# Optimization experiments

Measured on AMD Instinct MI355X. Metric: run time of the kernel, lower is better.

Reference implementation:

```python
"""Two-layer hybrid decoder trunk with interleaved token mixers and adaLN conditioning.

Layer 0: adaLN-RMSNorm -> mLSTM matrix memory (chunkwise-parallel, stabilised) -> gated residual
         adaLN-RMSNorm -> squared-ReLU MLP -> gated residual
Layer 1: adaLN-RMSNorm -> Griffin recurrent block (conv4 + RG-LRU, GeLU gate branch) -> gated residual
         adaLN-RMSNorm -> squared-ReLU MLP -> gated residual
Final RMSNorm with learned gain.

Inputs:  x (BATCH, SEQ, D_MODEL) float32, c (BATCH, D_MODEL) float32, per-layer weights.
Output:  (BATCH, SEQ, D_MODEL).
"""
import jax, jax.numpy as jnp
from jax import lax

D_MODEL = 2048
BATCH = 4
SEQ = 4096
DEPTH = 2

N_MIXERS = 2
N_LAYERS_A = (DEPTH + 1) // 2
N_LAYERS_B = DEPTH // 2

H_A = 8
QK_W = D_MODEL // 2
V_W = D_MODEL
DQK = QK_W // H_A
DV = V_W // H_A
CHUNK = 128
IN_A = 2 * QK_W + 2 * V_W + 2 * H_A

D_RNN = D_MODEL
N_BLOCKS = 8
BLOCK_W = D_RNN // N_BLOCKS
CONV_W = 4
RG_C = 8.0

D_FF = 4 * D_MODEL

EPS = 1e-6


def rms_norm(x):
    xf = x.astype(jnp.float32)
    return (xf * lax.rsqrt(jnp.mean(xf * xf, axis=-1, keepdims=True) + EPS)).astype(x.dtype)


def ada_modulate(x, c, w, b):
    mod = jax.nn.silu(c) @ w + b
    shift, scale, gate = jnp.split(mod, 3, axis=-1)
    h = rms_norm(x) * (1.0 + scale[:, None, :]) + shift[:, None, :]
    return h, gate[:, None, :]


def mlstm_chunkwise(q, k, v, li, lf):
    B, H, S, _ = q.shape
    nc = S // CHUNK

    def chunks(t):
        return jnp.moveaxis(t.reshape(B, H, nc, CHUNK, *t.shape[3:]), 2, 0)

    tri = jnp.tril(jnp.ones((CHUNK, CHUNK), dtype=bool))

    def step(carry, xs):
        C, n, m = carry
        qc, kc, vc, lic, lfc = xs
        b = jnp.cumsum(lfc, axis=-1)
        d = b[..., :, None] - b[..., None, :] + lic[..., None, :]
        d = jnp.where(tri, d, -jnp.inf)
        inter = b + m[..., None]
        m_t = jnp.maximum(inter, jnp.max(d, axis=-1))
        w_inter = jnp.exp(inter - m_t)
        p = jnp.exp(d - m_t[..., None]) * jnp.einsum("bhtd,bhsd->bhts", qc, kc)
        num = (w_inter[..., None] * jnp.einsum("bhtd,bhde->bhte", qc, C)
               + jnp.einsum("bhts,bhse->bhte", p, vc))
        den = w_inter * jnp.einsum("bhtd,bhd->bht", qc, n) + jnp.sum(p, axis=-1)
        h = num / jnp.maximum(jnp.abs(den), jnp.exp(-m_t))[..., None]
        b_last = b[..., -1]
        g = b_last[..., None] - b + lic
        m_new = jnp.maximum(b_last + m, jnp.max(g, axis=-1))
        wk = jnp.exp(g - m_new[..., None])
        decay = jnp.exp(b_last + m - m_new)
        C_new = decay[..., None, None] * C + jnp.einsum("bhs,bhsd,bhse->bhde", wk, kc, vc)
        n_new = decay[..., None] * n + jnp.einsum("bhs,bhsd->bhd", wk, kc)
        return (C_new, n_new, m_new), h

    init = (jnp.zeros((B, H, DQK, DV), jnp.float32),
            jnp.zeros((B, H, DQK), jnp.float32),
            jnp.zeros((B, H), jnp.float32))
    _, hs = lax.scan(step, init, (chunks(q), chunks(k), chunks(v), chunks(li), chunks(lf)))
    return jnp.moveaxis(hs, 0, 2).reshape(B, H, S, DV)


def mlstm_mixer(h, w_in, b_gate, norm_g, w_out):
    B, S, _ = h.shape
    proj = h @ w_in
    q, k, v, o, ig, fg = jnp.split(
        proj, [QK_W, 2 * QK_W, 2 * QK_W + V_W, 2 * QK_W + 2 * V_W, 2 * QK_W + 2 * V_W + H_A], axis=-1)
    q = q.reshape(B, S, H_A, DQK).transpose(0, 2, 1, 3).astype(jnp.float32) * (DQK ** -0.5)
    k = k.reshape(B, S, H_A, DQK).transpose(0, 2, 1, 3).astype(jnp.float32)
    v = v.reshape(B, S, H_A, DV).transpose(0, 2, 1, 3).astype(jnp.float32)
    li = (ig.astype(jnp.float32) + b_gate[0].astype(jnp.float32)).transpose(0, 2, 1)
    lf = jax.nn.log_sigmoid(fg.astype(jnp.float32) + b_gate[1].astype(jnp.float32)).transpose(0, 2, 1)
    hh = mlstm_chunkwise(q, k, v, li, lf).transpose(0, 2, 1, 3)
    hh = hh * lax.rsqrt(jnp.mean(hh * hh, axis=-1, keepdims=True) + EPS)
    hh = hh.reshape(B, S, V_W) * norm_g.astype(jnp.float32)
    return (hh.astype(h.dtype) * jax.nn.sigmoid(o)) @ w_out


def _lin_combine(e1, e2):
    a1, b1 = e1
    a2, b2 = e2
    return a1 * a2, a2 * b1 + b2


def rglru_mixer(h, w_in, conv_w, conv_b, w_ra, b_ra, w_ri, b_ri, lam, w_out):
    B, S, _ = h.shape
    xb, gb = jnp.split(h @ w_in, 2, axis=-1)
    xb = lax.conv_general_dilated(
        xb, conv_w[:, None, :], window_strides=(1,), padding=[(CONV_W - 1, 0)],
        dimension_numbers=("NWC", "WIO", "NWC"), feature_group_count=D_RNN) + conv_b
    xf = xb.astype(jnp.float32)
    xblk = xf.reshape(B, S, N_BLOCKS, BLOCK_W)
    r = jax.nn.sigmoid(jnp.einsum("bsnc,ncd->bsnd", xblk, w_ra.astype(jnp.float32)).reshape(B, S, D_RNN)
                       + b_ra.astype(jnp.float32))
    i = jax.nn.sigmoid(jnp.einsum("bsnc,ncd->bsnd", xblk, w_ri.astype(jnp.float32)).reshape(B, S, D_RNN)
                       + b_ri.astype(jnp.float32))
    log_a = -RG_C * r * jax.nn.softplus(-lam.astype(jnp.float32))
    a = jnp.exp(log_a)
    u = jnp.sqrt(-jnp.expm1(2.0 * log_a)) * (i * xf)
    _, hs = lax.associative_scan(_lin_combine, (a, u), axis=1)
    y = hs.astype(h.dtype) * jax.nn.gelu(gb)
    return y @ w_out


def sq_relu_mlp(h, w1, w2):
    return jnp.square(jax.nn.relu(h @ w1)) @ w2


def setup_inputs(seed: int = 0) -> dict:
    key = jax.random.key(seed)
    ks = jax.random.split(key, 20)
    f32 = jnp.float32
    nrm = lambda k, shape, scale: jax.random.normal(k, shape, f32) * scale
    s_rg = jax.random.uniform(ks[16], (N_LAYERS_B, D_RNN), f32, 0.9, 0.999) ** (1.0 / RG_C)
    return {
        "x": nrm(ks[0], (BATCH, SEQ, D_MODEL), 1.0),
        "c": nrm(ks[1], (BATCH, D_MODEL), 1.0),
        "ada_w": nrm(ks[2], (DEPTH, 2, D_MODEL, 3 * D_MODEL), 0.5 * D_MODEL ** -0.5),
        "ada_b": nrm(ks[3], (DEPTH, 2, 3 * D_MODEL), 0.02),
        "a_w_in": nrm(ks[4], (N_LAYERS_A, D_MODEL, IN_A), D_MODEL ** -0.5),
        "a_b_gate": jnp.stack([
            nrm(ks[5], (N_LAYERS_A, H_A), 0.1),
            3.0 + 3.0 * jax.random.uniform(ks[6], (N_LAYERS_A, H_A), f32)], axis=1),
        "a_norm_g": 1.0 + nrm(ks[7], (N_LAYERS_A, V_W), 0.02),
        "a_w_out": nrm(ks[8], (N_LAYERS_A, V_W, D_MODEL), V_W ** -0.5),
        "b_w_in": nrm(ks[9], (N_LAYERS_B, D_MODEL, 2 * D_RNN), D_MODEL ** -0.5),
        "b_conv_w": nrm(ks[10], (N_LAYERS_B, CONV_W, D_RNN), CONV_W ** -0.5),
        "b_conv_b": nrm(ks[11], (N_LAYERS_B, D_RNN), 0.02),
        "b_w_ra": nrm(ks[12], (N_LAYERS_B, N_BLOCKS, BLOCK_W, BLOCK_W), BLOCK_W ** -0.5),
        "b_b_ra": nrm(ks[13], (N_LAYERS_B, D_RNN), 0.02),
        "b_w_ri": nrm(ks[14], (N_LAYERS_B, N_BLOCKS, BLOCK_W, BLOCK_W), BLOCK_W ** -0.5),
        "b_b_ri": nrm(ks[15], (N_LAYERS_B, D_RNN), 0.02),
        "b_lam": jnp.log(s_rg / (1.0 - s_rg)),
        "b_w_out": nrm(ks[17], (N_LAYERS_B, D_RNN, D_MODEL), D_RNN ** -0.5),
        "mlp_w1": nrm(ks[18], (DEPTH, D_MODEL, D_FF), D_MODEL ** -0.5),
        "mlp_w2": nrm(ks[19], (DEPTH, D_FF, D_MODEL), D_FF ** -0.5),
        "final_g": 1.0 + nrm(jax.random.fold_in(key, 99), (D_MODEL,), 0.02),
    }


def reference(x, c, ada_w, ada_b, a_w_in, a_b_gate, a_norm_g, a_w_out,
              b_w_in, b_conv_w, b_conv_b, b_w_ra, b_b_ra, b_w_ri, b_b_ri, b_lam, b_w_out,
              mlp_w1, mlp_w2, final_g):
    for layer in range(DEPTH):
        slot = layer // N_MIXERS
        h, gate = ada_modulate(x, c, ada_w[layer, 0], ada_b[layer, 0])
        if layer % N_MIXERS == 0:
            y = mlstm_mixer(h, a_w_in[slot], a_b_gate[slot], a_norm_g[slot], a_w_out[slot])
        else:
            y = rglru_mixer(h, b_w_in[slot], b_conv_w[slot], b_conv_b[slot], b_w_ra[slot], b_b_ra[slot],
                            b_w_ri[slot], b_b_ri[slot], b_lam[slot], b_w_out[slot])
        x = x + gate * y
        h, gate = ada_modulate(x, c, ada_w[layer, 1], ada_b[layer, 1])
        x = x + gate * sq_relu_mlp(h, mlp_w1[layer], mlp_w2[layer])
    return rms_norm(x) * final_g
```

## Files before the change

### kernel.hip

```cpp
#include <hip/hip_runtime.h>
#include <hip/hip_cooperative_groups.h>
#include <cstdio>
namespace cg = cooperative_groups;

#define LAS __attribute__((address_space(3)))
typedef unsigned short bf16_t;
typedef short bf16x8 __attribute__((ext_vector_type(8)));
typedef float f32x4 __attribute__((ext_vector_type(4)));
typedef float f32x2 __attribute__((ext_vector_type(2)));
typedef unsigned u32x4 __attribute__((ext_vector_type(4)));
typedef unsigned u32x2 __attribute__((ext_vector_type(2)));

constexpr int DM = 2048, NBATCH = 4, SEQ = 4096, MTOK = NBATCH * SEQ, DFF = 8192;
constexpr int NH = 8, DQK = 128, DV = 256, CH = 128, NCHUNK = SEQ / CH, INA = 6160;
constexpr int SCH = 32, SCL = SEQ / SCH;
constexpr float EPS = 1e-6f;

constexpr size_t OFF_MOD = 0;
constexpr size_t SZ_MOD = 4ull * 4 * 6144 * 4;
constexpr size_t OFF_BAR = OFF_MOD + SZ_MOD;
constexpr size_t SZ_BAR = 3456 * 4;
constexpr size_t OFF_MOD64 = OFF_BAR + 16384;
constexpr size_t SZ_MOD64 = 4ull * 4 * 6144 * 8;
constexpr size_t OFF_CNT = OFF_MOD64 + SZ_MOD64;
// ... 7 lines not shown
constexpr size_t OFF_W = 8ull << 20;
static_assert(OFF_XCH + 4 * SZ_XCH1 <= OFF_W, "ctl region");
constexpr size_t OFF_W_AIN = OFF_W;
constexpr size_t OFF_W_AOUT = OFF_W_AIN + 6144ull * 2048 * 2;
constexpr size_t OFF_W_BIN = OFF_W_AOUT + 2048ull * 2048 * 2;
constexpr size_t OFF_W_BOUT = OFF_W_BIN + 4096ull * 2048 * 2;
constexpr size_t OFF_W_GATE = OFF_W_BOUT + 2048ull * 2048 * 2;
constexpr size_t OFF_W_1 = OFF_W_GATE + 4096ull * 256 * 2;
constexpr size_t OFF_W_2 = OFF_W_1 + 2ull * 8192 * 2048 * 2;
constexpr size_t OFF_XR = OFF_W_2 + 2ull * 8192 * 2048 * 2;
constexpr size_t OFF_SCR = OFF_XR + (size_t)MTOK * DM * 4;
constexpr size_t SZ_ROWB = (size_t)MTOK * DM * 2;
constexpr size_t S0_HB = OFF_SCR, S0_Q = S0_HB + SZ_ROWB, S0_K = S0_Q + SZ_ROWB / 2, S0_KT = S0_K + SZ_ROWB / 2, S0_VT = S0_KT + SZ_ROWB / 2,
                 S0_O = S0_VT + SZ_ROWB, S0_HH = S0_O + SZ_ROWB, S0_END = S0_HH + 2 * SZ_ROWB, S0_AB = S0_HB;
constexpr size_t SM_U = OFF_SCR + SZ_ROWB, SM_HB = OFF_SCR + 5 * SZ_ROWB;
constexpr size_t S1_HB = OFF_SCR, S1_XB = S1_HB + SZ_ROWB, S1_GB = S1_XB + SZ_ROWB, S1_XC = S1_GB + SZ_ROWB, S1_A = S1_HB, S1_AB = S1_XC;
constexpr size_t WS_NEED = S0_END;

constexpr int L_XB = 148864;
constexpr int LDS_BYTES = L_XB + 64;

typedef __bf16 bf16x2_t __attribute__((ext_vector_type(2)));
__device__ __forceinline__ unsigned cvt_pk_bf16(float lo, float hi) { const bf16x2_t r = __builtin_convertvector((f32x2){lo, hi}, bf16x2_t); return __builtin_bit_cast(unsigned, r); }
__device__ __forceinline__ float bf_lo(unsigned w) { return __uint_as_float(w << 16); }
__device__ __forceinline__ float bf_hi(unsigned w) { return __uint_as_float(w & 0xffff0000u); }
__device__ __forceinline__ float wave_sum(float v) {
#pragma unroll
    for (int o = 1; o < 64; o <<= 1) v += __shfl_xor(v, o);
    return v;
}
__device__ __forceinline__ float sigmoidf_(float x) { return 1.0f / (1.0f + __expf(-x)); }
// ... 82 lines not shown
        const long L = (long)i * G + c; if (L >= nwg) return false;
        int wgid = (int)L; { const int q = nwg / NXCD, r = nwg % NXCD, xcd = wgid % NXCD, off = wgid / NXCD; wgid = (xcd < r ? xcd * (q + 1) : r * (q + 1) + (xcd - r) * q) + off; }
        const int nig = WGM * nN, gid = wgid / nig, fm = gid * WGM, gsz = (nM - fm) < WGM ? (nM - fm) : WGM;
        u.pm = fm + ((wgid % nig) % gsz); u.pn = (wgid % nig) / gsz; return true;
    }
};

template <class Epi>
__device__ __forceinline__ void gemm_phase(LAS unsigned char* lds, const bf16_t* A, int lda, const bf16_t* Bt, int ldb, int M, int N, int K, int asel, const Epi& E, const int fixed_round = -1) {
    const int tid = opaque_tid(), wid = __builtin_amdgcn_readfirstlane(tid >> 6), lane = tid & 63, wr = wid >> 2, wc = wid & 3, fr = lane & 15, fq = lane >> 4;
    const int nt = K / BK;
    constexpr bool NOSWAP = Epi::NOSWAP;
    StaticOrder S; S.init(M, N, gridDim.x, blockIdx.x);
    unsigned voffA[2], voffB[2];
#pragma unroll
    for (int i = 0; i < 2; ++i) { int R, C; stage_rc(tid * 16 + i * 8192, R, C); const int Rb = (int)Epi::PERM == 2 ? (64 * (R >> 5) + perm32(R & 31)) : (Epi::PERM ? ((R & ~31) + perm32(R & 31)) : R);
        voffA[i] = (unsigned)(R * lda + C) * 2u; voffB[i] = (unsigned)(Rb * ldb + C) * 2u; }
    const size_t kstep = (size_t)(BK * 2);
    const size_t hstepA = (size_t)HALF * lda * 2, hstepB = (size_t)((int)Epi::PERM == 2 ? 32 : HALF) * ldb * 2;
    const size_t tstepA = 2 * hstepA, tstepB = (size_t)BM * ldb * 2;
    const unsigned ldsw = (unsigned)wid * 1024u;
    const int aoff = lds_byte(wr * 64 + fr, fq * 8), boff = lds_byte(wc * 32 + fr, fq * 8);
#define PG8_SA(b, h) (((b) * 2 + (h)) * HTB)
#define PG8_SB(b, h) ((4 + (b) * 2 + (h)) * HTB)
#define PG8_STAGE(bufoff, gbase, voff) do { _Pragma("unroll") for (int _i = 0; _i < 2; ++_i) \
        __builtin_amdgcn_global_load_lds((const unsigned*)((const char*)(gbase) + (voff)[_i]), (LAS unsigned*)(lds + (bufoff) + ldsw + _i * 8192), 16, 0, 0); } while (0)
#define PG8_LDA(dst, b, h) do { _Pragma("unroll") for (int m = 0; m < 4; ++m) _Pragma("unroll") for (int k = 0; k < 2; ++k) dst[m][k] = *(const LAS bf16x8*)(lds + PG8_SA(b, h) + aoff + m * 2048 + k * 1024); } while (0)
#define PG8_LDB(dst, b, h) do { _Pragma("unroll") for (int n = 0; n < 2; ++n) _Pragma("unroll") for (int k = 0; k < 2; ++k) dst[n][k] = *(const LAS bf16x8*)(lds + PG8_SB(b, h) + boff + n * 2048 + k * 1024); } while (0)
#define PG8_MMA(ai, bj, At, Bt_) do { __builtin_amdgcn_s_setprio(1); _Pragma("unroll") for (int m = 0; m < 4; ++m) _Pragma("unroll") for (int n = 0; n < 2; ++n) _Pragma("unroll") for (int k = 0; k < 2; ++k) \
        acc[ai][bj][m][n] = NOSWAP ? __builtin_amdgcn_mfma_f32_16x16x32_bf16(At[m][k], Bt_[n][k], acc[ai][bj][m][n], 0, 0, 0) : __builtin_amdgcn_mfma_f32_16x16x32_bf16(Bt_[n][k], At[m][k], acc[ai][bj][m][n], 0, 0, 0); __builtin_amdgcn_s_setprio(0); } while (0)
#define PG8_WAIT_V(n) asm volatile("s_waitcnt vmcnt(" #n ")" ::: "memory")
#define PG8_WAIT_L(n) asm volatile("s_waitcnt lgkmcnt(" #n ")" ::: "memory")
#define PG8_BAR __builtin_amdgcn_s_barrier()
#define PG8_SCHED __builtin_amdgcn_sched_barrier(0)
#define PG8_ABASE(u_) ((const char*)A + (size_t)(u_).pm * tstepA + (asel ? (size_t)((u_).pn >> 1) * 512 : (size_t)0))
// ... 62 lines not shown
#undef PG8_STAGE
#undef PG8_LDA
#undef PG8_LDB
#undef PG8_MMA
#undef PG8_WAIT_V
#undef PG8_WAIT_L
#undef PG8_BAR
#undef PG8_SCHED
#undef PG8_ABASE
}

typedef f32x4 AccT[2][2][4][2];

template <bool IN_F32>
struct EpiResid {
    static constexpr int PERM = 2; static constexpr bool NOSWAP = false, AFTER_DRAIN = false;
    const void* Xin; bf16_t* Xout; const float* gate;
    __device__ __forceinline__ void operator()(const AccT& acc, const Unit& u, int wr, int wc, int fr, int fq) const {
        const int row0 = u.pm * BM + wr * 64 + fr, col0 = u.pn * BM + wc * 64 + 8 * fq;
        const float* g = gate + (u.pm >> 4) * 6144 + col0;
        f32x4 gv[2][2];
#pragma unroll
        for (int bj = 0; bj < 2; ++bj)
#pragma unroll
            for (int n = 0; n < 2; ++n) gv[bj][n] = *(const f32x4*)(g + bj * 32 + n * 4);
#pragma unroll
        for (int ai = 0; ai < 2; ++ai) {
            f32x4 xin[4][2][2];
#pragma unroll
            for (int m = 0; m < 4; ++m) { const size_t off = (size_t)(row0 + ai * HALF + m * 16) * DM + col0;
#pragma unroll
                for (int bj = 0; bj < 2; ++bj) {
                    if (IN_F32) { xin[m][bj][0] = *(const f32x4*)((const float*)Xin + off + bj * 32); xin[m][bj][1] = *(const f32x4*)((const float*)Xin + off + bj * 32 + 4); }
                    else { const u32x4 w = *(const u32x4*)((const bf16_t*)Xin + off + bj * 32);
                        xin[m][bj][0] = (f32x4){bf_lo(w.x), bf_hi(w.x), bf_lo(w.y), bf_hi(w.y)}; xin[m][bj][1] = (f32x4){bf_lo(w.z), bf_hi(w.z), bf_lo(w.w), bf_hi(w.w)}; } } }
            asm volatile("" ::: "memory");
#pragma unroll
            for (int m = 0; m < 4; ++m) { const size_t off = (size_t)(row0 + ai * HALF + m * 16) * DM + col0;
#pragma unroll
                for (int bj = 0; bj < 2; ++bj) { const f32x4 v0 = xin[m][bj][0] + gv[bj][0] * acc[ai][bj][m][0], v1 = xin[m][bj][1] + gv[bj][1] * acc[ai][bj][m][1];
                    u32x4 w; w.x = cvt_pk_bf16(v0[0], v0[1]); w.y = cvt_pk_bf16(v0[2], v0[3]); w.z = cvt_pk_bf16(v1[0], v1[1]); w.w = cvt_pk_bf16(v1[2], v1[3]);
                    *(u32x4*)(Xout + off + bj * 32) = w; } }
            asm volatile("" ::: "memory");
        }
    }
};
template <bool IN_F32, bool FINAL>
struct EpiResidNorm {
    static constexpr int PERM = 2; static constexpr bool NOSWAP = false, AFTER_DRAIN = true;
    const void* Xin; bf16_t* Xout; const float* gate; const float* modn; bf16_t* H; const float* fg; float* OUT; unsigned* X; unsigned* cnt;
    __device__ __forceinline__ void fused(AccT& acc, const Unit& u, int wr, int wc, int fr, int fq, LAS unsigned char* lds) const {
        const int tid = opaque_tid(), wid = tid >> 6, lane = tid & 63;
        const int row0 = u.pm * BM + wr * 64 + fr, col0 = u.pn * BM + wc * 64 + 8 * fq, bb = u.pm >> 4;
        LAS float* P = (LAS float*)lds; LAS float* Ssh = (LAS float*)(lds + 8192);
        {
            const float* g = gate + bb * 6144 + col0;
            f32x4 gv[2][2];
#pragma unroll
            for (int bj = 0; bj < 2; ++bj)
#pragma unroll
                for (int n = 0; n < 2; ++n) gv[bj][n] = *(const f32x4*)(g + bj * 32 + n * 4);
#pragma unroll
            for (int ai = 0; ai < 2; ++ai) {
                f32x4 xin[4][2][2];
#pragma unroll
                for (int m = 0; m < 4; ++m) { const size_t off = (size_t)(row0 + ai * HALF + m * 16) * DM + col0;
#pragma unroll
                    for (int bj = 0; bj < 2; ++bj) {
                        if (IN_F32) { xin[m][bj][0] = *(const f32x4*)((const float*)Xin + off + bj * 32); xin[m][bj][1] = *(const f32x4*)((const float*)Xin + off + bj * 32 + 4); }
                        else { const u32x4 w = *(const u32x4*)((const bf16_t*)Xin + off + bj * 32);
                            xin[m][bj][0] = (f32x4){bf_lo(w.x), bf_hi(w.x), bf_lo(w.y), bf_hi(w.y)}; xin[m][bj][1] = (f32x4){bf_lo(w.z), bf_hi(w.z), bf_lo(w.w), bf_hi(w.w)}; } } }
                asm volatile("" ::: "memory");
#pragma unroll
                for (int m = 0; m < 4; ++m) { const size_t off = (size_t)(row0 + ai * HALF + m * 16) * DM + col0;
#pragma unroll
                    for (int bj = 0; bj < 2; ++bj) { const f32x4 v0 = xin[m][bj][0] + gv[bj][0] * acc[ai][bj][m][0], v1 = xin[m][bj][1] + gv[bj][1] * acc[ai][bj][m][1];
                        u32x4 w; w.x = cvt_pk_bf16(v0[0], v0[1]); w.y = cvt_pk_bf16(v0[2], v0[3]); w.z = cvt_pk_bf16(v1[0], v1[1]); w.w = cvt_pk_bf16(v1[2], v1[3]);
                        if (!FINAL) *(u32x4*)(Xout + off + bj * 32) = w;
                        acc[ai][bj][m][0] = (f32x4){bf_lo(w.x), bf_hi(w.x), bf_lo(w.y), bf_hi(w.y)}; acc[ai][bj][m][1] = (f32x4){bf_lo(w.z), bf_hi(w.z), bf_lo(w.w), bf_hi(w.w)}; } }
                asm volatile("" ::: "memory");
            }
        }
#pragma unroll
        for (int ai = 0; ai < 2; ++ai)
#pragma unroll
            for (int m = 0; m < 4; ++m) { float sq = 0.f;
#pragma unroll
                for (int bj = 0; bj < 2; ++bj)
#pragma unroll
                    for (int n = 0; n < 2; ++n) { const f32x4 x = acc[ai][bj][m][n]; sq += (x[0] * x[0] + x[1] * x[1]) + (x[2] * x[2] + x[3] * x[3]); }
                sq += __shfl_xor(sq, 16); sq += __shfl_xor(sq, 32);
                if (fq == 0) P[(ai * HALF + wr * 64 + m * 16 + fr) * 4 + wc] = sq; }
        WG_BARRIER_LDS();
// ... 3 lines not shown
        if (tid < 256 && lane == 0) __hip_atomic_fetch_add(cnt + 64 * u.pm, 1u, __ATOMIC_RELAXED, __HIP_MEMORY_SCOPE_AGENT);
        if (wid == 0) { unsigned spins = 0;
            while ((unsigned)__builtin_amdgcn_readfirstlane((int)__hip_atomic_load(cnt + 64 * u.pm, __ATOMIC_RELAXED, __HIP_MEMORY_SCOPE_AGENT)) < 32u) { __builtin_amdgcn_s_sleep(1); if (++spins > (1u << 22)) break; }
            __builtin_amdgcn_fence(__ATOMIC_ACQUIRE, "agent");
            asm volatile("s_waitcnt vmcnt(0)" ::: "memory"); }
        WG_BARRIER();
        if (tid < 256) { const unsigned* xp = X + ((size_t)u.pm * 256 + tid) * 8; float t = 0.f;
#pragma unroll
            for (int q = 0; q < 8; ++q) t += __uint_as_float(__hip_atomic_load(xp + q, __ATOMIC_RELAXED, __HIP_MEMORY_SCOPE_AGENT));
            Ssh[tid] = rsqrtf(t * (1.0f / DM) + EPS); }
        WG_BARRIER();
        f32x4 c0[2][2], c1[2][2];
#pragma unroll
        for (int bj = 0; bj < 2; ++bj)
#pragma unroll
            for (int n = 0; n < 2; ++n) { const int col = col0 + bj * 32 + n * 4;
                if (FINAL) { c0[bj][n] = *(const f32x4*)(fg + col); c1[bj][n] = (f32x4){0.f, 0.f, 0.f, 0.f}; }
                else { c0[bj][n] = *(const f32x4*)(modn + bb * 6144 + DM + col) + 1.0f; c1[bj][n] = *(const f32x4*)(modn + bb * 6144 + col); } }
#pragma unroll
        for (int ai = 0; ai < 2; ++ai)
#pragma unroll
            for (int m = 0; m < 4; ++m) { const int rl = ai * HALF + wr * 64 + m * 16 + fr; const float rstd = Ssh[rl]; const size_t off = (size_t)(row0 + ai * HALF + m * 16) * DM + col0;
#pragma unroll
                for (int bj = 0; bj < 2; ++bj) { const f32x4 o0 = acc[ai][bj][m][0] * rstd * c0[bj][0] + c1[bj][0], o1 = acc[ai][bj][m][1] * rstd * c0[bj][1] + c1[bj][1];
                    if (FINAL) { *(f32x4*)(OUT + off + bj * 32) = o0; *(f32x4*)(OUT + off + bj * 32 + 4) = o1; }
                    else { u32x4 w; w.x = cvt_pk_bf16(o0[0], o0[1]); w.y = cvt_pk_bf16(o0[2], o0[3]); w.z = cvt_pk_bf16(o1[0], o1[1]); w.w = cvt_pk_bf16(o1[2], o1[3]);
                        *(u32x4*)(H + off + bj * 32) = w; } } }
        WG_BARRIER_LDS();
    }
};
struct EpiSqRelu {
    static constexpr int PERM = 2; static constexpr bool NOSWAP = false, AFTER_DRAIN = false;
    bf16_t* O;
    __device__ __forceinline__ void operator()(const AccT& acc, const Unit& u, int wr, int wc, int fr, int fq) const {
        const int row0 = u.pm * BM + wr * 64 + fr, col0 = u.pn * BM + wc * 64 + 8 * fq;
#pragma unroll
        for (int ai = 0; ai < 2; ++ai)
#pragma unroll
            for (int m = 0; m < 4; ++m) { bf16_t* rowp = O + (size_t)(row0 + ai * HALF + m * 16) * DFF + col0;
#pragma unroll
                for (int bj = 0; bj < 2; ++bj) { f32x4 v0 = acc[ai][bj][m][0], v1 = acc[ai][bj][m][1];
#pragma unroll
                    for (int j = 0; j < 4; ++j) { float a = fmaxf(v0[j], 0.f), b = fmaxf(v1[j], 0.f); v0[j] = a * a; v1[j] = b * b; }
                    u32x4 w; w.x = cvt_pk_bf16(v0[0], v0[1]); w.y = cvt_pk_bf16(v0[2], v0[3]); w.z = cvt_pk_bf16(v1[0], v1[1]); w.w = cvt_pk_bf16(v1[2], v1[3]);
                    *(u32x4*)(rowp + bj * 32) = w; } }
    }
};
struct EpiProj {
    static constexpr int PERM = 2; static constexpr bool NOSWAP = false, AFTER_DRAIN = false;
    bf16_t *Q, *Kn, *KT, *VT, *O; int pn_off;
    __device__ __forceinline__ void operator()(const AccT& acc, const Unit& u, int wr, int wc, int fr, int fq) const {
        const int row0 = u.pm * BM + wr * 64 + fr;
        const int pn = u.pn + pn_off;
        const int cl = wc * 64 + 8 * fq;
        if (pn < 8) {
            bf16_t* base = pn < 4 ? Q : Kn; const int colt = (pn & 3) * BM; const float sc = pn < 4 ? 0.08838834764831845f : 1.0f;
#pragma unroll
            for (int ai = 0; ai < 2; ++ai)
#pragma unroll
                for (int m = 0; m < 4; ++m) { bf16_t* rowp = base + (size_t)(row0 + ai * HALF + m * 16) * 1024 + colt + cl;
#pragma unroll
                    for (int bj = 0; bj < 2; ++bj) { const f32x4 v0 = acc[ai][bj][m][0] * sc, v1 = acc[ai][bj][m][1] * sc;
                        u32x4 w; w.x = cvt_pk_bf16(v0[0], v0[1]); w.y = cvt_pk_bf16(v0[2], v0[3]); w.z = cvt_pk_bf16(v1[0], v1[1]); w.w = cvt_pk_bf16(v1[2], v1[3]);
                        *(u32x4*)(rowp + bj * 32) = w; } }
        }
        if (pn >= 16) {
            const int colt = (pn - 16) * BM;
#pragma unroll
            for (int ai = 0; ai < 2; ++ai)
#pragma unroll
                for (int m = 0; m < 4; ++m) { bf16_t* rowp = O + (size_t)(row0 + ai * HALF + m * 16) * DM + colt + cl;
#pragma unroll
                    for (int bj = 0; bj < 2; ++bj) { const f32x4 v0 = acc[ai][bj][m][0], v1 = acc[ai][bj][m][1];
                        u32x4 w; w.x = cvt_pk_bf16(v0[0], v0[1]); w.y = cvt_pk_bf16(v0[2], v0[3]); w.z = cvt_pk_bf16(v1[0], v1[1]); w.w = cvt_pk_bf16(v1[2], v1[3]);
                        *(u32x4*)(rowp + bj * 32) = w; } }
        }
        if (pn >= 4 && pn < 16) {
            const bool isk = pn < 8;
            bf16_t* base = isk ? KT : VT;
            const int feat0 = (isk ? (pn - 4) : (pn - 8)) * BM;
            const int bb = u.pm >> 4; const int s0 = (u.pm & 15) * BM + wr * 64 + fr;
            const size_t bbase = (size_t)bb * (isk ? 1024 : 2048);
#pragma unroll
            for (int ai = 0; ai < 2; ++ai)
#pragma unroll
                for (int m = 0; m < 4; ++m) { const int s = s0 + ai * HALF + m * 16;
#pragma unroll
                    for (int bj = 0; bj < 2; ++bj)
#pragma unroll
                        for (int n = 0; n < 2; ++n)
#pragma unroll
                            for (int j = 0; j < 4; ++j) { const int feat = feat0 + bj * 32 + cl + 4 * n + j;
                                const unsigned w = cvt_pk_bf16(acc[ai][bj][m][n][j], 0.f);
                                base[(bbase + feat) * SEQ + s] = (bf16_t)(w & 0xffffu); } }
        }
    }
};
struct EpiVT {
    static constexpr bool PERM = false, NOSWAP = true, AFTER_DRAIN = false;
    bf16_t* VT;
    __device__ __forceinline__ void operator()(const AccT& acc, const Unit& u, int wr, int wc, int fr, int fq) const {
        const int bb = u.pm >> 4, s0 = (u.pm & 15) * BM + wr * 64 + 4 * fq, feat0 = u.pn * BM + wc * 32 + fr;
#pragma unroll
        for (int bj = 0; bj < 2; ++bj)
#pragma unroll
            for (int n = 0; n < 2; ++n) { bf16_t* fp = VT + ((size_t)bb * 2048 + feat0 + bj * HALF + n * 16) * SEQ + s0;
#pragma unroll
                for (int ai = 0; ai < 2; ++ai)
#pragma unroll
                    for (int m = 0; m < 4; ++m) { const f32x4 v = acc[ai][bj][m][n]; u32x2 w; w.x = cvt_pk_bf16(v[0], v[1]); w.y = cvt_pk_bf16(v[2], v[3]);
                        *(u32x2*)(fp + ai * HALF + m * 16) = w; } }
    }
};
struct EpiRgIn {
    static constexpr int PERM = 2; static constexpr bool NOSWAP = false, AFTER_DRAIN = false;
    bf16_t *XB, *GB;
    __device__ __forceinline__ void operator()(const AccT& acc, const Unit& u, int wr, int wc, int fr, int fq) const {
        const int row0 = u.pm * BM + wr * 64 + fr; const bool isg = u.pn >= 8;
        bf16_t* base = isg ? GB : XB; const int col0 = (u.pn & 7) * BM + wc * 64 + 8 * fq;
#pragma unroll
        for (int ai = 0; ai < 2; ++ai)
#pragma unroll
            for (int m = 0; m < 4; ++m) { bf16_t* rowp = base + (size_t)(row0 + ai * HALF + m * 16) * DM + col0;
#pragma unroll
                for (int bj = 0; bj < 2; ++bj) { f32x4 v0 = acc[ai][bj][m][0], v1 = acc[ai][bj][m][1];
                    if (isg) {
#pragma unroll
                        for (int j = 0; j < 4; ++j) { float a = v0[j], b = v1[j];
                            const float ta = 1.5957691216057308f * (a + 0.044715f * a * a * a), tb = 1.5957691216057308f * (b + 0.044715f * b * b * b);
                            v0[j] = a * __builtin_amdgcn_rcpf(1.0f + __expf(-ta)); v1[j] = b * __builtin_amdgcn_rcpf(1.0f + __expf(-tb)); } }
                    u32x4 w; w.x = cvt_pk_bf16(v0[0], v0[1]); w.y = cvt_pk_bf16(v0[2], v0[3]); w.z = cvt_pk_bf16(v1[0], v1[1]); w.w = cvt_pk_bf16(v1[2], v1[3]);
                    *(u32x4*)(rowp + bj * 32) = w; } }
    }
};
struct EpiGate {
    static constexpr bool PERM = false, NOSWAP = false, AFTER_DRAIN = false;
    const bf16_t* XC; const float *b_ra, *b_ri, *lam; unsigned* AU;
    __device__ __forceinline__ void operator()(const AccT& acc, const Unit& u, int wr, int wc, int fr, int fq) const {
        const int row0 = u.pm * BM + wr * 64 + fr, ch0 = u.pn * HALF + wc * 32 + 4 * fq;
#pragma unroll
        for (int n = 0; n < 2; ++n) {
            u32x2 xw[2][4];
#pragma unroll
            for (int ai = 0; ai < 2; ++ai)
#pragma unroll
                for (int m = 0; m < 4; ++m) xw[ai][m] = *(const u32x2*)(XC + (size_t)(row0 + ai * HALF + m * 16) * DM + ch0 + 16 * n);
            const f32x4 bra = *(const f32x4*)(b_ra + ch0 + 16 * n), bri = *(const f32x4*)(b_ri + ch0 + 16 * n), l = *(const f32x4*)(lam + ch0 + 16 * n);
// ... 326 lines not shown
    const int r = idx >> 8, ch = (idx & 255) * 8, t = r & (SEQ - 1);
    u32x4 xv[4];
#pragma unroll
    for (int wv = 0; wv < 4; ++wv) { const int tt = t - 3 + wv; xv[wv] = (tt >= 0) ? *(const u32x4*)(XB + (size_t)(r - 3 + wv) * DM + ch) : (u32x4){0u, 0u, 0u, 0u}; }
    float acc[8];
    { const f32x4 b0 = *(const f32x4*)(cb + ch), b1 = *(const f32x4*)(cb + ch + 4);
#pragma unroll
      for (int j = 0; j < 4; ++j) { acc[j] = b0[j]; acc[4 + j] = b1[j]; } }
#pragma unroll
    for (int wv = 0; wv < 4; ++wv) { const f32x4 w0 = *(const f32x4*)(cw + wv * DM + ch), w1 = *(const f32x4*)(cw + wv * DM + ch + 4); const u32x4 x = xv[wv];
        acc[0] += w0[0] * bf_lo(x.x); acc[1] += w0[1] * bf_hi(x.x); acc[2] += w0[2] * bf_lo(x.y); acc[3] += w0[3] * bf_hi(x.y);
        acc[4] += w1[0] * bf_lo(x.z); acc[5] += w1[1] * bf_hi(x.z); acc[6] += w1[2] * bf_lo(x.w); acc[7] += w1[3] * bf_hi(x.w); }
    u32x4 o; o.x = cvt_pk_bf16(acc[0], acc[1]); o.y = cvt_pk_bf16(acc[2], acc[3]); o.z = cvt_pk_bf16(acc[4], acc[5]); o.w = cvt_pk_bf16(acc[6], acc[7]);
    *(u32x4*)(XC + (size_t)r * DM + ch) = o;
}
__device__ __forceinline__ void conv_phase(const bf16_t* XB, const float* cw, const float* cb, bf16_t* XC) {
    const int G = gridDim.x, rows_per = (MTOK + G - 1) / G, r0 = blockIdx.x * rows_per, r1 = min(MTOK, r0 + rows_per);
    const int tid = opaque_tid();
#pragma unroll 4
    for (int idx = r0 * 256 + tid; idx < r1 * 256; idx += 512) conv_item(XB, cw, cb, XC, idx);
}
__device__ __forceinline__ void scan1_phase(const unsigned* AU, float* PA, float* PH) {
    const int nth = gridDim.x * 512;
    for (int idx = blockIdx.x * 512 + opaque_tid(); idx < NBATCH * SCH * 1024; idx += nth) {
        const int ch = (idx & 1023) * 2, cc = (idx >> 10) & (SCH - 1), bb = idx >> 15;
        const size_t base = (size_t)(bb * SEQ + cc * SCL) * DM + ch;
        float h0 = 0.f, h1 = 0.f, p0 = 1.f, p1 = 1.f;
#pragma unroll 16
        for (int t = 0; t < SCL; ++t) { const u32x2 w = *(const u32x2*)(AU + base + (size_t)t * DM);
            const float a0 = 1.0f - bf_lo(w.x), a1 = 1.0f - bf_lo(w.y);
// ... 82 lines not shown
      gemm_phase(lds, (const bf16_t*)(ws + S0_HB), DM, (const bf16_t*)(ws + OFF_W_AIN) + (size_t)2048 * DM, DM, MTOK, 2048, DM, 0, e); }
    { EpiProj e{(bf16_t*)(ws + S0_Q), (bf16_t*)(ws + S0_K), (bf16_t*)(ws + S0_KT), (bf16_t*)(ws + S0_VT), (bf16_t*)(ws + S0_O), 16};
      gemm_phase(lds, (const bf16_t*)(ws + S0_HB), DM, (const bf16_t*)(ws + OFF_W_AIN) + (size_t)4096 * DM, DM, MTOK, 2048, DM, 0, e); }
    xcd_barrier(xb);
    mlstm_phase(lds, (const bf16_t*)(ws + S0_Q), (const bf16_t*)(ws + S0_K), (const bf16_t*)(ws + S0_KT), (const bf16_t*)(ws + S0_VT), (const float*)(ws + OFF_LI), (const float*)(ws + OFF_LF), (bf16_t*)(ws + S0_HH));
    xcd_barrier(xb);
    headnorm_phase((const bf16_t*)(ws + S0_HH), (const bf16_t*)(ws + S0_O), p.a_norm_g, (bf16_t*)(ws + S0_AB));
    xcd_barrier(xb);
    { EpiResidNorm<true, false> e{p.x, XR, MOD + 0 * 4 * 6144 + 4096, MOD + 1 * 4 * 6144, (bf16_t*)(ws + SM_HB), nullptr, nullptr, (unsigned*)(ws + OFF_XCH), (unsigned*)(ws + OFF_CNT)};
      gemm_phase(lds, (const bf16_t*)(ws + S0_AB), DM, (const bf16_t*)(ws + OFF_W_AOUT), DM, MTOK, DM, DM, 0, e, 0);
      gemm_phase(lds, (const bf16_t*)(ws + S0_AB), DM, (const bf16_t*)(ws + OFF_W_AOUT), DM, MTOK, DM, DM, 0, e, 1); }
    xcd_barrier(xb);
    mlp_block(p, lds, xb, 0);
    { EpiRgIn e{(bf16_t*)(ws + S1_XB), (bf16_t*)(ws + S1_GB)};
      gemm_phase(lds, (const bf16_t*)(ws + S1_HB), DM, (const bf16_t*)(ws + OFF_W_BIN), DM, MTOK, 4096, DM, 0, e); }
    xcd_barrier(xb);
    conv_phase((const bf16_t*)(ws + S1_XB), p.b_conv_w, p.b_conv_b, (bf16_t*)(ws + S1_XC));
    xcd_barrier(xb);
    { EpiGate e{(const bf16_t*)(ws + S1_XC), p.b_b_ra, p.b_b_ri, p.b_lam, (unsigned*)(ws + S1_A)};
      gemm_phase(lds, (const bf16_t*)(ws + S1_XC), DM, (const bf16_t*)(ws + OFF_W_GATE), 256, MTOK, 4096, 256, 1, e); }
    scan1_own_tiles((const unsigned*)(ws + S1_A), (float*)(ws + OFF_SCAN), (float*)(ws + OFF_SCAN) + NBATCH * SCH * DM);
    xcd_barrier(xb);
    scan2_phase((const unsigned*)(ws + S1_A), (const float*)(ws + OFF_SCAN), (const float*)(ws + OFF_SCAN) + NBATCH * SCH * DM, (const bf16_t*)(ws + S1_GB), (bf16_t*)(ws + S1_AB));
    xcd_barrier(xb);
    { EpiResidNorm<false, false> e{XR, XR, MOD + 2 * 4 * 6144 + 4096, MOD + 3 * 4 * 6144, (bf16_t*)(ws + SM_HB), nullptr, nullptr, (unsigned*)(ws + OFF_XCH + 2 * SZ_XCH1), (unsigned*)(ws + OFF_CNT) + 2 * 64 * 64};
      gemm_phase(lds, (const bf16_t*)(ws + S1_AB), DM, (const bf16_t*)(ws + OFF_W_BOUT), DM, MTOK, DM, DM, 0, e, 0);
      gemm_phase(lds, (const bf16_t*)(ws + S1_AB), DM, (const bf16_t*)(ws + OFF_W_BOUT), DM, MTOK, DM, DM, 0, e, 1); }
    xcd_barrier(xb);
    mlp_block(p, lds, xb, 1);

}

extern "C" void kernel_launch(void* const* d_in, const int* in_sizes, int n_in, void* d_out, int out_size, void* d_ws, size_t ws_size, hipStream_t stream) {
// ... 22 lines not shown
```

Before: 3.541 ms.

## Fuse causal conv into owning tiles after input GEMM, defer halo rows past barrier

```diff
diff --git a/kernel.hip b/kernel.hip
--- a/kernel.hip
+++ b/kernel.hip
@@ -45,7 +45,7 @@
 constexpr size_t S0_HB = OFF_SCR, S0_Q = S0_HB + SZ_ROWB, S0_K = S0_Q + SZ_ROWB / 2, S0_KT = S0_K + SZ_ROWB / 2, S0_VT = S0_KT + SZ_ROWB / 2,
                  S0_O = S0_VT + SZ_ROWB, S0_HH = S0_O + SZ_ROWB, S0_END = S0_HH + 2 * SZ_ROWB, S0_AB = S0_HB;
 constexpr size_t SM_U = OFF_SCR + SZ_ROWB, SM_HB = OFF_SCR + 5 * SZ_ROWB;
-constexpr size_t S1_HB = OFF_SCR, S1_XB = S1_HB + SZ_ROWB, S1_GB = S1_XB + SZ_ROWB, S1_XC = S1_GB + SZ_ROWB, S1_A = S1_HB, S1_AB = S1_XC;
+constexpr size_t S1_HB = OFF_SCR, S1_XB = S1_HB + SZ_ROWB, S1_GB = S1_XB + SZ_ROWB, S1_XC = S1_GB + SZ_ROWB, S1_A = S1_XC + SZ_ROWB  , S1_AB = S1_XC;
 constexpr size_t WS_NEED = S0_END;
 
 constexpr int L_XB = 148864;
@@ -158,11 +158,11 @@
     StaticOrder S; S.init(M, N, gridDim.x, blockIdx.x);
     unsigned voffA[2], voffB[2];
 #pragma unroll
-    for (int i = 0; i < 2; ++i) { int R, C; stage_rc(tid * 16 + i * 8192, R, C); const int Rb = (int)Epi::PERM == 2 ? (64 * (R >> 5) + perm32(R & 31)) : (Epi::PERM ? ((R & ~31) + perm32(R & 31)) : R);
+    for (int i = 0; i < 2; ++i) { int R, C; stage_rc(tid * 16 + i * 8192, R, C); const int Rb = Epi::PERM ? ((R & ~31) + perm32(R & 31)) : R;
         voffA[i] = (unsigned)(R * lda + C) * 2u; voffB[i] = (unsigned)(Rb * ldb + C) * 2u; }
     const size_t kstep = (size_t)(BK * 2);
-    const size_t hstepA = (size_t)HALF * lda * 2, hstepB = (size_t)((int)Epi::PERM == 2 ? 32 : HALF) * ldb * 2;
-    const size_t tstepA = 2 * hstepA, tstepB = (size_t)BM * ldb * 2;
+    const size_t hstepA = (size_t)HALF * lda * 2, hstepB = (size_t)HALF * ldb * 2;
+    const size_t tstepA = 2 * hstepA, tstepB = 2 * hstepB;
     const unsigned ldsw = (unsigned)wid * 1024u;
     const int aoff = lds_byte(wr * 64 + fr, fq * 8), boff = lds_byte(wc * 32 + fr, fq * 8);
 #define PG8_SA(b, h) (((b) * 2 + (h)) * HTB)
@@ -255,16 +255,16 @@
 
 template <bool IN_F32>
 struct EpiResid {
-    static constexpr int PERM = 2; static constexpr bool NOSWAP = false, AFTER_DRAIN = false;
+    static constexpr bool PERM = true, NOSWAP = false, AFTER_DRAIN = false;
     const void* Xin; bf16_t* Xout; const float* gate;
     __device__ __forceinline__ void operator()(const AccT& acc, const Unit& u, int wr, int wc, int fr, int fq) const {
-        const int row0 = u.pm * BM + wr * 64 + fr, col0 = u.pn * BM + wc * 64 + 8 * fq;
+        const int row0 = u.pm * BM + wr * 64 + fr, col0 = u.pn * BM + wc * 32 + 8 * fq;
         const float* g = gate + (u.pm >> 4) * 6144 + col0;
         f32x4 gv[2][2];
 #pragma unroll
         for (int bj = 0; bj < 2; ++bj)
 #pragma unroll
-            for (int n = 0; n < 2; ++n) gv[bj][n] = *(const f32x4*)(g + bj * 32 + n * 4);
+            for (int n = 0; n < 2; ++n) gv[bj][n] = *(const f32x4*)(g + bj * HALF + n * 4);
 #pragma unroll
         for (int ai = 0; ai < 2; ++ai) {
             f32x4 xin[4][2][2];
@@ -272,8 +272,8 @@
             for (int m = 0; m < 4; ++m) { const size_t off = (size_t)(row0 + ai * HALF + m * 16) * DM + col0;
 #pragma unroll
                 for (int bj = 0; bj < 2; ++bj) {
-                    if (IN_F32) { xin[m][bj][0] = *(const f32x4*)((const float*)Xin + off + bj * 32); xin[m][bj][1] = *(const f32x4*)((const float*)Xin + off + bj * 32 + 4); }
-                    else { const u32x4 w = *(const u32x4*)((const bf16_t*)Xin + off + bj * 32);
+                    if (IN_F32) { xin[m][bj][0] = *(const f32x4*)((const float*)Xin + off + bj * HALF); xin[m][bj][1] = *(const f32x4*)((const float*)Xin + off + bj * HALF + 4); }
+                    else { const u32x4 w = *(const u32x4*)((const bf16_t*)Xin + off + bj * HALF);
                         xin[m][bj][0] = (f32x4){bf_lo(w.x), bf_hi(w.x), bf_lo(w.y), bf_hi(w.y)}; xin[m][bj][1] = (f32x4){bf_lo(w.z), bf_hi(w.z), bf_lo(w.w), bf_hi(w.w)}; } } }
             asm volatile("" ::: "memory");
 #pragma unroll
@@ -281,18 +281,18 @@
 #pragma unroll
                 for (int bj = 0; bj < 2; ++bj) { const f32x4 v0 = xin[m][bj][0] + gv[bj][0] * acc[ai][bj][m][0], v1 = xin[m][bj][1] + gv[bj][1] * acc[ai][bj][m][1];
                     u32x4 w; w.x = cvt_pk_bf16(v0[0], v0[1]); w.y = cvt_pk_bf16(v0[2], v0[3]); w.z = cvt_pk_bf16(v1[0], v1[1]); w.w = cvt_pk_bf16(v1[2], v1[3]);
-                    *(u32x4*)(Xout + off + bj * 32) = w; } }
+                    *(u32x4*)(Xout + off + bj * HALF) = w; } }
             asm volatile("" ::: "memory");
         }
     }
 };
 template <bool IN_F32, bool FINAL>
 struct EpiResidNorm {
-    static constexpr int PERM = 2; static constexpr bool NOSWAP = false, AFTER_DRAIN = true;
+    static constexpr bool PERM = true, NOSWAP = false, AFTER_DRAIN = true;
     const void* Xin; bf16_t* Xout; const float* gate; const float* modn; bf16_t* H; const float* fg; float* OUT; unsigned* X; unsigned* cnt;
     __device__ __forceinline__ void fused(AccT& acc, const Unit& u, int wr, int wc, int fr, int fq, LAS unsigned char* lds) const {
         const int tid = opaque_tid(), wid = tid >> 6, lane = tid & 63;
-        const int row0 = u.pm * BM + wr * 64 + fr, col0 = u.pn * BM + wc * 64 + 8 * fq, bb = u.pm >> 4;
+        const int row0 = u.pm * BM + wr * 64 + fr, col0 = u.pn * BM + wc * 32 + 8 * fq, bb = u.pm >> 4;
         LAS float* P = (LAS float*)lds; LAS float* Ssh = (LAS float*)(lds + 8192);
         {
             const float* g = gate + bb * 6144 + col0;
@@ -300,7 +300,7 @@
 #pragma unroll
             for (int bj = 0; bj < 2; ++bj)
 #pragma unroll
-                for (int n = 0; n < 2; ++n) gv[bj][n] = *(const f32x4*)(g + bj * 32 + n * 4);
+                for (int n = 0; n < 2; ++n) gv[bj][n] = *(const f32x4*)(g + bj * HALF + n * 4);
 #pragma unroll
             for (int ai = 0; ai < 2; ++ai) {
                 f32x4 xin[4][2][2];
@@ -308,8 +308,8 @@
                 for (int m = 0; m < 4; ++m) { const size_t off = (size_t)(row0 + ai * HALF + m * 16) * DM + col0;
 #pragma unroll
                     for (int bj = 0; bj < 2; ++bj) {
-                        if (IN_F32) { xin[m][bj][0] = *(const f32x4*)((const float*)Xin + off + bj * 32); xin[m][bj][1] = *(const f32x4*)((const float*)Xin + off + bj * 32 + 4); }
-                        else { const u32x4 w = *(const u32x4*)((const bf16_t*)Xin + off + bj * 32);
+                        if (IN_F32) { xin[m][bj][0] = *(const f32x4*)((const float*)Xin + off + bj * HALF); xin[m][bj][1] = *(const f32x4*)((const float*)Xin + off + bj * HALF + 4); }
+                        else { const u32x4 w = *(const u32x4*)((const bf16_t*)Xin + off + bj * HALF);
                             xin[m][bj][0] = (f32x4){bf_lo(w.x), bf_hi(w.x), bf_lo(w.y), bf_hi(w.y)}; xin[m][bj][1] = (f32x4){bf_lo(w.z), bf_hi(w.z), bf_lo(w.w), bf_hi(w.w)}; } } }
                 asm volatile("" ::: "memory");
 #pragma unroll
@@ -317,7 +317,7 @@
 #pragma unroll
                     for (int bj = 0; bj < 2; ++bj) { const f32x4 v0 = xin[m][bj][0] + gv[bj][0] * acc[ai][bj][m][0], v1 = xin[m][bj][1] + gv[bj][1] * acc[ai][bj][m][1];
                         u32x4 w; w.x = cvt_pk_bf16(v0[0], v0[1]); w.y = cvt_pk_bf16(v0[2], v0[3]); w.z = cvt_pk_bf16(v1[0], v1[1]); w.w = cvt_pk_bf16(v1[2], v1[3]);
-                        if (!FINAL) *(u32x4*)(Xout + off + bj * 32) = w;
+                        if (!FINAL) *(u32x4*)(Xout + off + bj * HALF) = w;
                         acc[ai][bj][m][0] = (f32x4){bf_lo(w.x), bf_hi(w.x), bf_lo(w.y), bf_hi(w.y)}; acc[ai][bj][m][1] = (f32x4){bf_lo(w.z), bf_hi(w.z), bf_lo(w.w), bf_hi(w.w)}; } }
                 asm volatile("" ::: "memory");
             }
@@ -351,7 +351,7 @@
 #pragma unroll
         for (int bj = 0; bj < 2; ++bj)
 #pragma unroll
-            for (int n = 0; n < 2; ++n) { const int col = col0 + bj * 32 + n * 4;
+            for (int n = 0; n < 2; ++n) { const int col = col0 + bj * HALF + n * 4;
                 if (FINAL) { c0[bj][n] = *(const f32x4*)(fg + col); c1[bj][n] = (f32x4){0.f, 0.f, 0.f, 0.f}; }
                 else { c0[bj][n] = *(const f32x4*)(modn + bb * 6144 + DM + col) + 1.0f; c1[bj][n] = *(const f32x4*)(modn + bb * 6144 + col); } }
 #pragma unroll
@@ -360,17 +360,17 @@
             for (int m = 0; m < 4; ++m) { const int rl = ai * HALF + wr * 64 + m * 16 + fr; const float rstd = Ssh[rl]; const size_t off = (size_t)(row0 + ai * HALF + m * 16) * DM + col0;
 #pragma unroll
                 for (int bj = 0; bj < 2; ++bj) { const f32x4 o0 = acc[ai][bj][m][0] * rstd * c0[bj][0] + c1[bj][0], o1 = acc[ai][bj][m][1] * rstd * c0[bj][1] + c1[bj][1];
-                    if (FINAL) { *(f32x4*)(OUT + off + bj * 32) = o0; *(f32x4*)(OUT + off + bj * 32 + 4) = o1; }
+                    if (FINAL) { *(f32x4*)(OUT + off + bj * HALF) = o0; *(f32x4*)(OUT + off + bj * HALF + 4) = o1; }
                     else { u32x4 w; w.x = cvt_pk_bf16(o0[0], o0[1]); w.y = cvt_pk_bf16(o0[2], o0[3]); w.z = cvt_pk_bf16(o1[0], o1[1]); w.w = cvt_pk_bf16(o1[2], o1[3]);
-                        *(u32x4*)(H + off + bj * 32) = w; } } }
+                        *(u32x4*)(H + off + bj * HALF) = w; } } }
         WG_BARRIER_LDS();
     }
 };
 struct EpiSqRelu {
-    static constexpr int PERM = 2; static constexpr bool NOSWAP = false, AFTER_DRAIN = false;
+    static constexpr bool PERM = true, NOSWAP = false, AFTER_DRAIN = false;
     bf16_t* O;
     __device__ __forceinline__ void operator()(const AccT& acc, const Unit& u, int wr, int wc, int fr, int fq) const {
-        const int row0 = u.pm * BM + wr * 64 + fr, col0 = u.pn * BM + wc * 64 + 8 * fq;
+        const int row0 = u.pm * BM + wr * 64 + fr, col0 = u.pn * BM + wc * 32 + 8 * fq;
 #pragma unroll
         for (int ai = 0; ai < 2; ++ai)
 #pragma unroll
@@ -380,16 +380,16 @@
 #pragma unroll
                     for (int j = 0; j < 4; ++j) { float a = fmaxf(v0[j], 0.f), b = fmaxf(v1[j], 0.f); v0[j] = a * a; v1[j] = b * b; }
                     u32x4 w; w.x = cvt_pk_bf16(v0[0], v0[1]); w.y = cvt_pk_bf16(v0[2], v0[3]); w.z = cvt_pk_bf16(v1[0], v1[1]); w.w = cvt_pk_bf16(v1[2], v1[3]);
-                    *(u32x4*)(rowp + bj * 32) = w; } }
+                    *(u32x4*)(rowp + bj * HALF) = w; } }
     }
 };
 struct EpiProj {
-    static constexpr int PERM = 2; static constexpr bool NOSWAP = false, AFTER_DRAIN = false;
+    static constexpr bool PERM = true, NOSWAP = false, AFTER_DRAIN = false;
     bf16_t *Q, *Kn, *KT, *VT, *O; int pn_off;
     __device__ __forceinline__ void operator()(const AccT& acc, const Unit& u, int wr, int wc, int fr, int fq) const {
         const int row0 = u.pm * BM + wr * 64 + fr;
         const int pn = u.pn + pn_off;
-        const int cl = wc * 64 + 8 * fq;
+        const int cl = wc * 32 + 8 * fq;
         if (pn < 8) {
             bf16_t* base = pn < 4 ? Q : Kn; const int colt = (pn & 3) * BM; const float sc = pn < 4 ? 0.08838834764831845f : 1.0f;
 #pragma unroll
@@ -399,7 +399,7 @@
 #pragma unroll
                     for (int bj = 0; bj < 2; ++bj) { const f32x4 v0 = acc[ai][bj][m][0] * sc, v1 = acc[ai][bj][m][1] * sc;
                         u32x4 w; w.x = cvt_pk_bf16(v0[0], v0[1]); w.y = cvt_pk_bf16(v0[2], v0[3]); w.z = cvt_pk_bf16(v1[0], v1[1]); w.w = cvt_pk_bf16(v1[2], v1[3]);
-                        *(u32x4*)(rowp + bj * 32) = w; } }
+                        *(u32x4*)(rowp + bj * HALF) = w; } }
         }
         if (pn >= 16) {
             const int colt = (pn - 16) * BM;
@@ -410,7 +410,7 @@
 #pragma unroll
                     for (int bj = 0; bj < 2; ++bj) { const f32x4 v0 = acc[ai][bj][m][0], v1 = acc[ai][bj][m][1];
                         u32x4 w; w.x = cvt_pk_bf16(v0[0], v0[1]); w.y = cvt_pk_bf16(v0[2], v0[3]); w.z = cvt_pk_bf16(v1[0], v1[1]); w.w = cvt_pk_bf16(v1[2], v1[3]);
-                        *(u32x4*)(rowp + bj * 32) = w; } }
+                        *(u32x4*)(rowp + bj * HALF) = w; } }
         }
         if (pn >= 4 && pn < 16) {
             const bool isk = pn < 8;
@@ -427,7 +427,7 @@
 #pragma unroll
                         for (int n = 0; n < 2; ++n)
 #pragma unroll
-                            for (int j = 0; j < 4; ++j) { const int feat = feat0 + bj * 32 + cl + 4 * n + j;
+                            for (int j = 0; j < 4; ++j) { const int feat = feat0 + bj * HALF + cl + 4 * n + j;
                                 const unsigned w = cvt_pk_bf16(acc[ai][bj][m][n][j], 0.f);
                                 base[(bbase + feat) * SEQ + s] = (bf16_t)(w & 0xffffu); } }
         }
@@ -450,11 +450,11 @@
     }
 };
 struct EpiRgIn {
-    static constexpr int PERM = 2; static constexpr bool NOSWAP = false, AFTER_DRAIN = false;
+    static constexpr bool PERM = true, NOSWAP = false, AFTER_DRAIN = false;
     bf16_t *XB, *GB;
     __device__ __forceinline__ void operator()(const AccT& acc, const Unit& u, int wr, int wc, int fr, int fq) const {
         const int row0 = u.pm * BM + wr * 64 + fr; const bool isg = u.pn >= 8;
-        bf16_t* base = isg ? GB : XB; const int col0 = (u.pn & 7) * BM + wc * 64 + 8 * fq;
+        bf16_t* base = isg ? GB : XB; const int col0 = (u.pn & 7) * BM + wc * 32 + 8 * fq;
 #pragma unroll
         for (int ai = 0; ai < 2; ++ai)
 #pragma unroll
@@ -467,7 +467,7 @@
                             const float ta = 1.5957691216057308f * (a + 0.044715f * a * a * a), tb = 1.5957691216057308f * (b + 0.044715f * b * b * b);
                             v0[j] = a * __builtin_amdgcn_rcpf(1.0f + __expf(-ta)); v1[j] = b * __builtin_amdgcn_rcpf(1.0f + __expf(-tb)); } }
                     u32x4 w; w.x = cvt_pk_bf16(v0[0], v0[1]); w.y = cvt_pk_bf16(v0[2], v0[3]); w.z = cvt_pk_bf16(v1[0], v1[1]); w.w = cvt_pk_bf16(v1[2], v1[3]);
-                    *(u32x4*)(rowp + bj * 32) = w; } }
+                    *(u32x4*)(rowp + bj * HALF) = w; } }
     }
 };
 struct EpiGate {
@@ -824,6 +824,42 @@
     u32x4 o; o.x = cvt_pk_bf16(acc[0], acc[1]); o.y = cvt_pk_bf16(acc[2], acc[3]); o.z = cvt_pk_bf16(acc[4], acc[5]); o.w = cvt_pk_bf16(acc[6], acc[7]);
     *(u32x4*)(XC + (size_t)r * DM + ch) = o;
 }
+__device__ __forceinline__ void conv_own_tiles(const bf16_t* XB, const float* cw, const float* cb, bf16_t* XC) {
+    const int tid = opaque_tid(), cg = tid & 31, rb = tid >> 5;
+    StaticOrder S; S.init(MTOK, 4096, gridDim.x, blockIdx.x);
+    for (int i = 0; ; ++i) {
+        Unit u; if (!S.next(i, u)) break;
+        if (u.pn >= 8) continue;
+        const int ch = u.pn * 256 + cg * 8; const size_t row0 = (size_t)u.pm * 256 + rb * 16;
+        f32x4 w0[4], w1[4];
+#pragma unroll
+        for (int wv = 0; wv < 4; ++wv) { w0[wv] = *(const f32x4*)(cw + wv * DM + ch); w1[wv] = *(const f32x4*)(cw + wv * DM + ch + 4); }
+        const f32x4 b0 = *(const f32x4*)(cb + ch), b1 = *(const f32x4*)(cb + ch + 4);
+        u32x4 xr[19];
+#pragma unroll
+        for (int k = 0; k < 19; ++k) xr[k] = (rb == 0 && k < 3) ? (u32x4){0u, 0u, 0u, 0u} : *(const u32x4*)(XB + (row0 + k - 3) * DM + ch);
+#pragma unroll
+        for (int r = 0; r < 16; ++r) {
+            if (rb == 0 && r < 3) continue;
+            f32x4 a0 = b0, a1 = b1;
+#pragma unroll
+            for (int wv = 0; wv < 4; ++wv) { const u32x4 x = xr[r + wv];
+                a0 += w0[wv] * (f32x4){bf_lo(x.x), bf_hi(x.x), bf_lo(x.y), bf_hi(x.y)}; a1 += w1[wv] * (f32x4){bf_lo(x.z), bf_hi(x.z), bf_lo(x.w), bf_hi(x.w)}; }
+            u32x4 o; o.x = cvt_pk_bf16(a0[0], a0[1]); o.y = cvt_pk_bf16(a0[2], a0[3]); o.z = cvt_pk_bf16(a1[0], a1[1]); o.w = cvt_pk_bf16(a1[2], a1[3]);
+            *(u32x4*)(XC + (row0 + r) * DM + ch) = o; }
+    }
+}
+__device__ __forceinline__ void conv_halo_rows(const bf16_t* XB, const float* cw, const float* cb, bf16_t* XC) {
+    const int tid = opaque_tid();
+    StaticOrder S; S.init(MTOK, 4096, gridDim.x, blockIdx.x);
+    for (int i0 = 0; ; i0 += 4) {
+        Unit u; if (!S.next(i0, u)) break;
+        const int ui = i0 + tid / 96, rem = tid % 96;
+        if (tid < 384 && S.next(ui, u)) { const int r = u.pm * 256 + (rem >> 5); conv_item(XB, cw, cb, XC, r * 256 + (u.pn >> 1) * 32 + (rem & 31)); }
+    }
+    asm volatile("s_waitcnt vmcnt(0)" ::: "memory");
+    __syncthreads();
+}
 __device__ __forceinline__ void conv_phase(const bf16_t* XB, const float* cw, const float* cb, bf16_t* XC) {
     const int G = gridDim.x, rows_per = (MTOK + G - 1) / G, r0 = blockIdx.x * rows_per, r1 = min(MTOK, r0 + rows_per);
     const int tid = opaque_tid();
@@ -936,9 +972,9 @@
     mlp_block(p, lds, xb, 0);
     { EpiRgIn e{(bf16_t*)(ws + S1_XB), (bf16_t*)(ws + S1_GB)};
       gemm_phase(lds, (const bf16_t*)(ws + S1_HB), DM, (const bf16_t*)(ws + OFF_W_BIN), DM, MTOK, 4096, DM, 0, e); }
+    conv_own_tiles((const bf16_t*)(ws + S1_XB), p.b_conv_w, p.b_conv_b, (bf16_t*)(ws + S1_XC));
     xcd_barrier(xb);
-    conv_phase((const bf16_t*)(ws + S1_XB), p.b_conv_w, p.b_conv_b, (bf16_t*)(ws + S1_XC));
-    xcd_barrier(xb);
+    conv_halo_rows((const bf16_t*)(ws + S1_XB), p.b_conv_w, p.b_conv_b, (bf16_t*)(ws + S1_XC));
     { EpiGate e{(const bf16_t*)(ws + S1_XC), p.b_b_ra, p.b_b_ri, p.b_lam, (unsigned*)(ws + S1_A)};
       gemm_phase(lds, (const bf16_t*)(ws + S1_XC), DM, (const bf16_t*)(ws + OFF_W_GATE), 256, MTOK, 4096, 256, 1, e); }
     scan1_own_tiles((const unsigned*)(ws + S1_A), (float*)(ws + OFF_SCAN), (float*)(ws + OFF_SCAN) + NBATCH * SCH * DM);
```

Result: no change. 3.515 ms (-0.7%).
